# Kernel tuning notes

Measured on AMD Instinct MI355X. Metric: run time of the kernel, lower is better.

Reference implementation:

```python
import math
import jax
import jax.numpy as jnp
from jax import lax

D_MODEL = 1024
BATCH = 16
SEQ = 4096
DEPTH = 2

MEM_LEN = 256
N_EVEN = (DEPTH + 1) // 2
N_ODD = DEPTH // 2
NORM_EPS = 1e-6

RW_HEAD_DIM = 64
RW_DIM = D_MODEL // 2
RW_HEADS = RW_DIM // RW_HEAD_DIM
RW_DECAY_RANK = 64
RW_A_RANK = 64
RW_GATE_RANK = 128
RW_GN_EPS = 64e-5
RW_PROJ = 3 * RW_DIM + RW_DECAY_RANK + RW_A_RANK + RW_GATE_RANK

SSD_HEAD_DIM = 64
SSD_DIM = D_MODEL // 2
SSD_HEADS = SSD_DIM // SSD_HEAD_DIM
SSD_GROUPS = 2
SSD_STATE = 128
SSD_CONV = 3
SSD_CHUNK = 128
SSD_CONV_DIM = SSD_DIM + 2 * SSD_GROUPS * SSD_STATE
SSD_PROJ = SSD_DIM + SSD_CONV_DIM + SSD_HEADS

AB_PROJ = RW_PROJ + SSD_PROJ
AB_OUT = RW_DIM + SSD_DIM

HG_HEADS = 8
HG_KEY_DIM = 128
HG_VAL_DIM = D_MODEL // HG_HEADS
HG_KEY_WIDTH = HG_HEADS * HG_KEY_DIM
HG_VAL_WIDTH = HG_HEADS * HG_VAL_DIM
HG_CHUNK = 64
HG_PROJ = 3 * HG_KEY_WIDTH + 2 * HG_VAL_WIDTH

XA_HEADS = 4
XA_HEAD_DIM = D_MODEL // XA_HEADS
FFN_DIM = ((8 * D_MODEL + 3 * 256 - 1) // (3 * 256)) * 256


def rms_norm(x, gain):
    xf = x.astype(jnp.float32)
    y = xf * lax.rsqrt(jnp.mean(xf * xf, axis=-1, keepdims=True) + NORM_EPS)
    return (y * gain.astype(jnp.float32)).astype(x.dtype)


def flip_time(z):
    return jnp.flip(z, axis=1)


def centred_shift(z):
    prev = jnp.pad(z[:, :-1], ((0, 0), (1, 0), (0, 0)))
    nxt = jnp.pad(z[:, 1:], ((0, 0), (0, 1), (0, 0)))
    return 0.5 * (prev + nxt)


def centred_depthwise_conv(u, w, b):
    out = lax.conv_general_dilated(
        u, w[:, None, :].astype(u.dtype), window_strides=(1,),
        padding=[(SSD_CONV // 2, SSD_CONV // 2)],
        dimension_numbers=('NWC', 'WIO', 'NWC'), feature_group_count=u.shape[-1])
    return out + b.astype(u.dtype)


def rwkv7_scan(r, w, k, v, kk, a):
    nb, _, nh, n = r.shape

    def step(state, inp):
        r_t, w_t, k_t, v_t, kk_t, a_t = inp
        sa = jnp.einsum('bhvk,bhk->bhv', state, -kk_t)
        state = (state * w_t[:, :, None, :]
                 + sa[..., None] * (kk_t * a_t)[:, :, None, :]
                 + v_t[..., None] * k_t[:, :, None, :])
        return state, jnp.einsum('bhvk,bhk->bhv', state, r_t)

    xs = tuple(jnp.moveaxis(z, 1, 0) for z in (r, w, k, v, kk, a))
    _, out = lax.scan(step, jnp.zeros((nb, nh, n, n), jnp.float32), xs)
    return jnp.moveaxis(out, 0, 1)


def rwkv7_branch(p, w0, w2, a0, a2, g2, k_k, k_a, r_k, gn_w, gn_b):
    nb, t, _ = p.shape
    o1, o2, o3 = RW_DIM, 2 * RW_DIM, 3 * RW_DIM
    o4 = o3 + RW_DECAY_RANK
    o5 = o4 + RW_A_RANK
    r, k, v = p[..., :o1], p[..., o1:o2], p[..., o2:o3]
    wd, ad, gd = p[..., o3:o4], p[..., o4:o5], p[..., o5:]

    def heads(z):
        return z.reshape(nb, t, RW_HEADS, RW_HEAD_DIM)

    a = jax.nn.sigmoid(a0 + ad @ a2)
    g = jax.nn.sigmoid(gd) @ g2
    kk = heads(k * k_k)
    kk = kk / jnp.maximum(jnp.linalg.norm(kk, axis=-1, keepdims=True), 1e-12)
    k = k * (1.0 + (a - 1.0) * k_a)
    w_lora = jnp.tanh(wd)

    def decay(d):
        w = -jax.nn.softplus(-(w0[d] + w_lora @ w2[d])) - 0.5
        return heads(jnp.exp(-jnp.exp(w)))

    rh, kh, vh, ah = heads(r), heads(k), heads(v), heads(a)
    o_fwd = rwkv7_scan(rh, decay(0), kh, vh, kk, ah)
    o_bwd = flip_time(rwkv7_scan(flip_time(rh), flip_time(decay(1)), flip_time(kh),
                                 flip_time(vh), flip_time(kk), flip_time(ah)))
    o = o_fwd + o_bwd
    mu = jnp.mean(o, axis=-1, keepdims=True)
    var = jnp.mean(jnp.square(o - mu), axis=-1, keepdims=True)
    o = (o - mu) * lax.rsqrt(var + RW_GN_EPS)
    o = o * gn_w.reshape(RW_HEADS, RW_HEAD_DIM) + gn_b.reshape(RW_HEADS, RW_HEAD_DIM)
    o = o + jnp.sum(rh * kh * r_k, axis=-1, keepdims=True) * vh
    return o.reshape(nb, t, RW_DIM) * g


def ssd_chunked(xs, dt, a, bm, cm):
    nb, t = xs.shape[0], xs.shape[1]
    nc, L = t // SSD_CHUNK, SSD_CHUNK
    J = SSD_HEADS // SSD_GROUPS
    xdt = (xs * dt[..., None]).reshape(nb, nc, L, SSD_GROUPS, J, SSD_HEAD_DIM)
    la = (dt * a).reshape(nb, nc, L, SSD_GROUPS, J).transpose(0, 3, 4, 1, 2)
    bc = bm.reshape(nb, nc, L, SSD_GROUPS, SSD_STATE)
    cc = cm.reshape(nb, nc, L, SSD_GROUPS, SSD_STATE)
    cum = jnp.cumsum(la, axis=-1)
    tri = jnp.tril(jnp.ones((L, L), bool))
    decay = jnp.exp(jnp.where(tri, cum[..., :, None] - cum[..., None, :], -jnp.inf))
    scores = jnp.einsum('bclgn,bcsgn->bgcls', cc, bc)
    y_diag = jnp.einsum('bgjcls,bcsgjp->bclgjp', scores[:, :, None] * decay, xdt)
    states = jnp.einsum('bclgn,bgjcl,bclgjp->bcgjpn', bc, jnp.exp(cum[..., -1:] - cum), xdt)
    tot = jnp.pad(cum[..., -1], ((0, 0), (0, 0), (0, 0), (1, 0)))
    ctot = jnp.cumsum(tot, axis=-1)
    tri_c = jnp.tril(jnp.ones((nc + 1, nc + 1), bool))
    decay_c = jnp.exp(jnp.where(tri_c, ctot[..., :, None] - ctot[..., None, :], -jnp.inf))
    states = jnp.concatenate([jnp.zeros_like(states[:, :1]), states], axis=1)
    carried = jnp.einsum('bgjzc,bcgjpn->bzgjpn', decay_c, states)[:, :-1]
    y_off = jnp.einsum('bclgn,bcgjpn,bgjcl->bclgjp', cc, carried, jnp.exp(cum))
    return (y_diag + y_off).reshape(nb, t, SSD_HEADS, SSD_HEAD_DIM)


def ssd_branch(p, conv_w, conv_b, dt_bias, a_log, d_skip, norm_w):
    nb, t, _ = p.shape
    gn = SSD_GROUPS * SSD_STATE
    z = p[..., :SSD_DIM].astype(jnp.float32)
    xbc = p[..., SSD_DIM:SSD_DIM + SSD_CONV_DIM]
    dt_raw = p[..., SSD_DIM + SSD_CONV_DIM:].astype(jnp.float32)
    xbc = jax.nn.silu(centred_depthwise_conv(xbc, conv_w, conv_b)).astype(jnp.float32)
    xs = xbc[..., :SSD_DIM].reshape(nb, t, SSD_HEADS, SSD_HEAD_DIM)
    bm = xbc[..., SSD_DIM:SSD_DIM + gn].reshape(nb, t, SSD_GROUPS, SSD_STATE)
    cm = xbc[..., SSD_DIM + gn:].reshape(nb, t, SSD_GROUPS, SSD_STATE)
    dt_f = jax.nn.softplus(dt_raw + dt_bias[0])
    dt_b = jax.nn.softplus(dt_raw + dt_bias[1])
    y_f = ssd_chunked(xs, dt_f, -jnp.exp(a_log[0]), bm, cm)
    y_b = flip_time(ssd_chunked(flip_time(xs), flip_time(dt_b), -jnp.exp(a_log[1]),
                                flip_time(bm), flip_time(cm)))
    y = y_f + y_b + d_skip[:, None] * xs
    y = (y.reshape(nb, t, SSD_DIM) * jax.nn.silu(z)).reshape(nb, t, SSD_GROUPS, SSD_DIM // SSD_GROUPS)
    y = y * lax.rsqrt(jnp.mean(y * y, axis=-1, keepdims=True) + NORM_EPS)
    return y.reshape(nb, t, SSD_DIM) * norm_w


def rwkv_ssd_mixer(h, w_in, w_out, rw_mu, rw_w0, rw_w2, rw_a0, rw_a2, rw_g2, rw_k_k, rw_k_a,
                   rw_r_k, rw_gn_w, rw_gn_b, ssd_conv_w, ssd_conv_b, ssd_dt_bias, ssd_a_log,
                   ssd_d, ssd_norm_w):
    p = h @ w_in
    p_rw = p[..., :RW_PROJ].astype(jnp.float32)
    p_rw = p_rw + rw_mu * (centred_shift(p_rw) - p_rw)
    o_rw = rwkv7_branch(p_rw, rw_w0, rw_w2, rw_a0, rw_a2, rw_g2, rw_k_k, rw_k_a, rw_r_k,
                        rw_gn_w, rw_gn_b)
    o_ssd = ssd_branch(p[..., RW_PROJ:], ssd_conv_w, ssd_conv_b, ssd_dt_bias, ssd_a_log,
                       ssd_d, ssd_norm_w)
    o = jnp.concatenate([o_rw, o_ssd], axis=-1).astype(h.dtype)
    return o @ w_out


def gla_chunked(q, k, v, log_f):
    nb, t, nh, dk = q.shape
    dv = v.shape[-1]
    nc, L = t // HG_CHUNK, HG_CHUNK

    def to_chunks(z):
        return z.reshape(nb, nc, L, nh, z.shape[-1]).transpose(1, 0, 3, 2, 4)

    tri = jnp.tril(jnp.ones((L, L), bool))[..., None]

    def step(state, inp):
        qc, kc, vc, gc = inp
        bcum = jnp.cumsum(gc, axis=2)
        decay = jnp.exp(jnp.where(tri, bcum[:, :, :, None, :] - bcum[:, :, None, :, :], -jnp.inf))
        attn = jnp.einsum('bhld,bhlsd,bhsd->bhls', qc, decay, kc)
        out = (jnp.einsum('bhls,bhsv->bhlv', attn, vc)
               + jnp.einsum('bhld,bhdv->bhlv', qc * jnp.exp(bcum), state))
        last = bcum[:, :, -1:, :]
        state = (state * jnp.exp(bcum[:, :, -1, :])[..., None]
                 + jnp.einsum('bhsd,bhsv->bhdv', kc * jnp.exp(last - bcum), vc))
        return state, out

    xs = (to_chunks(q), to_chunks(k), to_chunks(v), to_chunks(log_f))
    _, out = lax.scan(step, jnp.zeros((nb, nh, dk, dv), jnp.float32), xs)
    return out.transpose(1, 0, 3, 2, 4).reshape(nb, t, nh, dv)


def hgrn2_mixer(h, w_in, w_out, norm_w, lb):
    nb, t, _ = h.shape
    kw, vw = HG_KEY_WIDTH, HG_VAL_WIDTH
    p = (h @ w_in).astype(jnp.float32)
    q, f_fwd, f_bwd = p[..., :kw], p[..., kw:2 * kw], p[..., 2 * kw:3 * kw]
    i, g = p[..., 3 * kw:3 * kw + vw], p[..., 3 * kw + vw:]

    def kheads(z):
        return z.reshape(nb, t, HG_HEADS, HG_KEY_DIM)

    def gates(f_raw):
        f = lb + (1.0 - lb) * jax.nn.sigmoid(f_raw)
        return kheads(1.0 - f), kheads(jnp.log(f))

    k_f, lf_f = gates(f_fwd)
    k_b, lf_b = gates(f_bwd)
    qh = kheads(q)
    ih = i.reshape(nb, t, HG_HEADS, HG_VAL_DIM)
    o = (gla_chunked(qh, k_f, ih, lf_f)
         + flip_time(gla_chunked(flip_time(qh), flip_time(k_b), flip_time(ih), flip_time(lf_b))))
    o = o * lax.rsqrt(jnp.mean(o * o, axis=-1, keepdims=True) + NORM_EPS)
    o = o * norm_w.reshape(HG_HEADS, HG_VAL_DIM)
    o = o.reshape(nb, t, vw) * jax.nn.silu(g)
    return o.astype(h.dtype) @ w_out


def memory_cross_attention(h, m, wq, wkv, wo):
    nb, t, _ = h.shape
    nm = m.shape[1]
# ... rest of the reference not shown
```

## Files before the change

### kernel.hip

```cpp
#include <hip/hip_runtime.h>
#include <hip/hip_cooperative_groups.h>
#include <cstdio>
#include <cstdint>
namespace cg = cooperative_groups;

#ifndef MK_COOP
#define MK_COOP 1
#endif

#define LAS __attribute__((address_space(3)))
typedef unsigned short bf16_t;
typedef short bf16x8 __attribute__((ext_vector_type(8)));
typedef float f32x4 __attribute__((ext_vector_type(4)));
typedef float f32x2 __attribute__((ext_vector_type(2)));
typedef unsigned u32x4 __attribute__((ext_vector_type(4)));
typedef unsigned u32x2 __attribute__((ext_vector_type(2)));

constexpr int NB = 16, SEQ = 4096, T = NB * SEQ, D = 1024;
constexpr int ABPAD = 3584, ABP = 3336;
constexpr int HGP = 5120;
constexpr int FFN = 2816;
constexpr int NPHASE = 23;

constexpr size_t MiB = 1u << 20;
constexpr size_t WS_WAB = 1 * MiB, WS_WABO = 8 * MiB, WS_WHG = 10 * MiB, WS_WHGO = 20 * MiB, WS_WQ = 22 * MiB, WS_WKV = 26 * MiB, WS_WO = 34 * MiB,
                 WS_WF1 = 38 * MiB, WS_WF2 = 60 * MiB, WS_G2T = 71 * MiB, WS_MEMN = 72 * MiB, WS_KMEM = 88 * MiB, WS_VT = 104 * MiB,
                 WS_PS = 120 * MiB, WS_H = 128 * MiB, WS_P = 256 * MiB, WS_PATT = 384 * MiB, WS_OMIX0 = 704 * MiB, WS_OMIX1 = 896 * MiB, WS_END = 1024 * MiB;
constexpr size_t DO_STATES = 0, DO_G = 128 * MiB, DO_SG = 192 * MiB, DO_BONUS = 208 * MiB, DO_TOT = 210 * MiB;

constexpr int LDS_BYTES = 151552;
constexpr int XLDS_OFF = 131072;

__device__ __forceinline__ unsigned f2bf(float f) { unsigned u = __builtin_bit_cast(unsigned, f); return (u + 0x7fffu + ((u >> 16) & 1u)) >> 16; }
__device__ __forceinline__ unsigned pk2(float lo, float hi) { return f2bf(lo) | (f2bf(hi) << 16); }
__device__ __forceinline__ float bf2f(unsigned short b) { return __builtin_bit_cast(float, (unsigned)b << 16); }
__device__ __forceinline__ float bflo(unsigned u) { return __builtin_bit_cast(float, u << 16); }
__device__ __forceinline__ float bfhi(unsigned u) { return __builtin_bit_cast(float, u & 0xffff0000u); }
__device__ __forceinline__ float frcp(float x) { return __builtin_amdgcn_rcpf(x); }
__device__ __forceinline__ float sigmoidf_(float x) { return frcp(1.0f + __expf(-x)); }
__device__ __forceinline__ float siluf_(float x) { return x * frcp(1.0f + __expf(-x)); }
__device__ __forceinline__ float wave_sum(float v) {
#pragma unroll
    for (int o = 1; o < 64; o <<= 1) v += __shfl_xor(v, o);
    return v;
}
// ... 269 lines not shown
    const float rs = rsqrtf(wave_sum(s) * (1.f / D) + 1e-6f);
    const f32x4* gr = (const f32x4*)gain + lane; u32x2* o8 = (u32x2*)orow + lane;
#pragma unroll
    for (int j = 0; j < 4; ++j) { const f32x4 g = gr[64 * j]; u32x2 w; w.x = pk2(v[j].x * rs * g.x, v[j].y * rs * g.y); w.y = pk2(v[j].z * rs * g.z, v[j].w * rs * g.w); o8[64 * j] = w; }
}
__device__ __forceinline__ void rms_rows_phase(const float* X, const float* gain, bf16_t* H, int nrows, int gw, int NGW, int lane) {
    for (int m = gw; m < nrows; m += NGW) rms_row_bf16(X + (size_t)m * D, gain, H + (size_t)m * D, lane);
}

__device__ __forceinline__ void rwkv_chain(LAS unsigned char* lds, int cid, const bf16_t* P0, const float* mu, const float* w0, const float* w2, const float* a0, const float* a2,
                                           const float* k_k, const float* k_a, const float* r_k, bf16_t* ORW, bf16_t* SG, float* BONUS) {
    const int tid = threadIdx.x, lane = tid & 63, wid = tid >> 6, fr = lane & 15, fq = lane >> 4;
    const int b = cid >> 4, h = (cid >> 1) & 7, dir = cid & 1;
    LAS float* rS = (LAS float*)(lds); LAS float* kS = (LAS float*)(lds + 8192); LAS float* vS = (LAS float*)(lds + 16384); LAS float* wS = (LAS float*)(lds + 24576);
    LAS float* nkS = (LAS float*)(lds + 32768); LAS float* bS = (LAS float*)(lds + 40960); LAS float* preA = (LAS float*)(lds + 49152); LAS float* preW = (LAS float*)(lds + 57344);
    LAS float* oS = (LAS float*)(lds + 106496); LAS bf16_t* adB = (LAS bf16_t*)(lds + 73728); LAS bf16_t* wdB = (LAS bf16_t*)(lds + 78336);
    LAS bf16_t* a2B = (LAS bf16_t*)(lds + 82944); LAS bf16_t* w2B = (LAS bf16_t*)(lds + 92160); LAS float* cst = (LAS float*)(lds + 101376);
    __syncthreads();
    for (int e = tid; e < 64 * 64; e += 512) { const int j = e & 63, r = e >> 6;
        a2B[j * 72 + r] = (bf16_t)f2bf(a2[r * 512 + h * 64 + j]); w2B[j * 72 + r] = (bf16_t)f2bf(w2[(dir * 64 + r) * 512 + h * 64 + j]); }
    if (tid < 64) { const int j = tid, c = h * 64 + j;
        cst[0 * 64 + j] = a0[c]; cst[1 * 64 + j] = w0[dir * 512 + c]; cst[2 * 64 + j] = k_k[c]; cst[3 * 64 + j] = k_a[c]; cst[4 * 64 + j] = r_k[c];
        cst[5 * 64 + j] = mu[c]; cst[6 * 64 + j] = mu[512 + c]; cst[7 * 64 + j] = mu[1024 + c]; cst[8 * 64 + j] = mu[1536 + j]; cst[9 * 64 + j] = mu[1600 + j];
        cst[10 * 64 + j] = (j < 16) ? mu[1664 + h * 16 + j] : 0.f; }
    f32x2 Sa0 = (f32x2){0.f, 0.f}, Sa1 = Sa0, Sb0 = Sa0, Sb1 = Sa0;
    const int rp2 = tid >> 4, part = tid & 15;
    __syncthreads();
    const bf16_t* Pb = P0 + (size_t)b * SEQ * ABPAD;
    unsigned rc[10], rpv[10], rnx[10]; unsigned short gcv = 0, gpv = 0, gnv = 0;
#define RW_IDX(i) const int grp = (i) >> 1; const int idx_ = tid + 512 * ((i) & 1); const int tok = idx_ >> 5, c2 = (idx_ & 31) * 2; \
                  const int gcol = (grp == 0 ? h * 64 : grp == 1 ? 512 + h * 64 : grp == 2 ? 1024 + h * 64 : grp == 3 ? 1536 : 1600) + c2;
#define RW_ISSUE(t0n) do { _Pragma("unroll") for (int i = 0; i < 10; ++i) { RW_IDX(i) const int t = (t0n) + tok; const bf16_t* p = Pb + (size_t)t * ABPAD + gcol; \
            rc[i] = *(const unsigned*)p; rpv[i] = (t > 0) ? *(const unsigned*)(p - ABPAD) : 0u; rnx[i] = (t < SEQ - 1) ? *(const unsigned*)(p + ABPAD) : 0u; } \
        if (dir == 0) { const int tok = tid >> 4, c = tid & 15, t = (t0n) + tok; const bf16_t* p = Pb + (size_t)t * ABPAD + 1664 + h * 16 + c; \
            gcv = *p; gpv = (t > 0) ? *(p - ABPAD) : (unsigned short)0; gnv = (t < SEQ - 1) ? *(p + ABPAD) : (unsigned short)0; } } while (0)
    RW_ISSUE(dir ? 127 * 32 : 0);
    for (int cc = 0; cc < 128; ++cc) {
        const int t0 = dir ? (127 - cc) * 32 : cc * 32;
#pragma unroll
        for (int i = 0; i < 10; ++i) { RW_IDX(i) (void)gcol;
            const unsigned cur = rc[i], prv = rpv[i], nxt = rnx[i];
            const float m0 = cst[(5 + grp) * 64 + c2], m1 = cst[(5 + grp) * 64 + c2 + 1];
            const float c0 = bflo(cur), c1 = bfhi(cur);
            const float x0 = c0 + m0 * (0.5f * (bflo(prv) + bflo(nxt)) - c0), x1 = c1 + m1 * (0.5f * (bfhi(prv) + bfhi(nxt)) - c1);
            if (grp == 0) { *(LAS f32x2*)(rS + tok * 64 + c2) = (f32x2){x0, x1}; }
            else if (grp == 1) { *(LAS f32x2*)(kS + tok * 64 + c2) = (f32x2){x0, x1}; }
            else if (grp == 2) { *(LAS f32x2*)(vS + tok * 64 + c2) = (f32x2){x0, x1}; }
            else if (grp == 3) { const float e0 = __expf(2.f * x0), e1 = __expf(2.f * x1); *(LAS unsigned*)(wdB + tok * 72 + c2) = pk2(1.f - 2.f * frcp(e0 + 1.f), 1.f - 2.f * frcp(e1 + 1.f)); }
            else { *(LAS unsigned*)(adB + tok * 72 + c2) = pk2(x0, x1); }
        }
        if (dir == 0) {
            const int tok = tid >> 4, c = tid & 15, t = t0 + tok;
            const float cur = bf2f(gcv), prv = bf2f(gpv), nxt = bf2f(gnv);
            const float x = cur + cst[10 * 64 + c] * (0.5f * (prv + nxt) - cur);
            SG[((size_t)b * SEQ + t) * 128 + h * 16 + c] = (bf16_t)f2bf(sigmoidf_(x));
        }
        __syncthreads();
        if (cc + 1 < 128) { const int t0n = dir ? (126 - cc) * 32 : (cc + 1) * 32; RW_ISSUE(t0n); }
        { const int mat = wid >> 2, ntile = wid & 3; const LAS bf16_t* Aop = mat ? wdB : adB; const LAS bf16_t* Bop = mat ? w2B : a2B; LAS float* pre = mat ? preW : preA;
#pragma unroll
          for (int mt = 0; mt < 2; ++mt) { f32x4 acc = (f32x4){0.f, 0.f, 0.f, 0.f};
#pragma unroll
              for (int ks = 0; ks < 2; ++ks) acc = mfma16(ldsfrag(Bop, 72, ntile * 16, ks * 32, fr, fq), ldsfrag(Aop, 72, mt * 16, ks * 32, fr, fq), acc);
              *(LAS f32x4*)(pre + (mt * 16 + fr) * 64 + ntile * 16 + fq * 4) = acc; } }
        __syncthreads();
        { const int tok = tid >> 4, c0 = (tid & 15) * 4; float kkr[4], av[4], kp[4], wv[4]; float ss = 0.f, bon = 0.f;
#pragma unroll
          for (int i = 0; i < 4; ++i) { const int c = c0 + i, ix = tok * 64 + c;
              const float a = sigmoidf_(cst[c] + preA[ix]); const float sg = sigmoidf_(cst[64 + c] + preW[ix]);
              wv[i] = __expf(-0.60653065971f * sg);
              const float kraw = kS[ix]; kkr[i] = kraw * cst[128 + c]; ss += kkr[i] * kkr[i];
              kp[i] = kraw * (1.0f + (a - 1.0f) * cst[192 + c]); av[i] = a; bon += rS[ix] * kp[i] * cst[256 + c]; }
          ss += dppf<0xB1>(ss); bon += dppf<0xB1>(bon); ss += dppf<0x4E>(ss); bon += dppf<0x4E>(bon);
          ss += dppf<0x141>(ss); bon += dppf<0x141>(bon); ss += dppf<0x140>(ss); bon += dppf<0x140>(bon);
          const float inv = frcp(fmaxf(__builtin_amdgcn_sqrtf(ss), 1e-12f));
          f32x4 o_nk, o_b, o_k, o_w;
#pragma unroll
          for (int i = 0; i < 4; ++i) { const float kk = kkr[i] * inv; o_nk[i] = -kk; o_b[i] = kk * av[i]; o_k[i] = kp[i]; o_w[i] = wv[i]; }
          *(LAS f32x4*)(nkS + tok * 64 + c0) = o_nk; *(LAS f32x4*)(bS + tok * 64 + c0) = o_b; *(LAS f32x4*)(kS + tok * 64 + c0) = o_k; *(LAS f32x4*)(wS + tok * 64 + c0) = o_w;
          if (dir == 0 && (tid & 15) == 0) BONUS[((size_t)b * SEQ + t0 + tok) * 8 + h] = bon; }
        __syncthreads();
#pragma unroll 4
        for (int s = 0; s < 32; ++s) {
            const int tt = dir ? 31 - s : s; const int o4 = tt * 64 + part * 4;
            const f32x4 wv = *(const LAS f32x4*)(wS + o4), nv = *(const LAS f32x4*)(nkS + o4), bv = *(const LAS f32x4*)(bS + o4), kv = *(const LAS f32x4*)(kS + o4), rv = *(const LAS f32x4*)(rS + o4);
            const f32x2 vv = *(const LAS f32x2*)(vS + tt * 64 + 2 * rp2);
            const f32x2 w0 = (f32x2){wv[0], wv[1]}, w1 = (f32x2){wv[2], wv[3]}, n0 = (f32x2){nv[0], nv[1]}, n1 = (f32x2){nv[2], nv[3]};
            const f32x2 b0 = (f32x2){bv[0], bv[1]}, b1 = (f32x2){bv[2], bv[3]}, k0 = (f32x2){kv[0], kv[1]}, k1 = (f32x2){kv[2], kv[3]}, r0 = (f32x2){rv[0], rv[1]}, r1 = (f32x2){rv[2], rv[3]};
            const f32x2 pa = Sa0 * n0 + Sa1 * n1, pb = Sb0 * n0 + Sb1 * n1;
            float saA = pa.x + pa.y, saB = pb.x + pb.y;
            saA += dppf<0xB1>(saA); saB += dppf<0xB1>(saB); saA += dppf<0x4E>(saA); saB += dppf<0x4E>(saB);
            saA += dppf<0x141>(saA); saB += dppf<0x141>(saB); saA += dppf<0x140>(saA); saB += dppf<0x140>(saB);
            const f32x2 sA = (f32x2){saA, saA}, sB = (f32x2){saB, saB}, vA = (f32x2){vv.x, vv.x}, vB = (f32x2){vv.y, vv.y};
            Sa0 = Sa0 * w0 + (b0 * sA + k0 * vA); Sa1 = Sa1 * w1 + (b1 * sA + k1 * vA);
            Sb0 = Sb0 * w0 + (b0 * sB + k0 * vB); Sb1 = Sb1 * w1 + (b1 * sB + k1 * vB);
            const f32x2 qa = Sa0 * r0 + Sa1 * r1, qb = Sb0 * r0 + Sb1 * r1;
            float oA = qa.x + qa.y, oB = qb.x + qb.y;
            oA += dppf<0xB1>(oA); oB += dppf<0xB1>(oB); oA += dppf<0x4E>(oA); oB += dppf<0x4E>(oB);
            if ((part & 3) == 0) *(LAS f32x2*)(oS + (part >> 2) * 2048 + tt * 64 + 2 * rp2) = (f32x2){oA, oB};
        }
        __syncthreads();
        { const int tok = tid >> 4, c0 = (tid & 15) * 4; const f32x4 o = (*(const LAS f32x4*)(oS + tok * 64 + c0) + *(const LAS f32x4*)(oS + 2048 + tok * 64 + c0)) + (*(const LAS f32x4*)(oS + 4096 + tok * 64 + c0) + *(const LAS f32x4*)(oS + 6144 + tok * 64 + c0));
          u32x2 w; w.x = pk2(o[0], o[1]); w.y = pk2(o[2], o[3]);
          *(u32x2*)(ORW + (size_t)dir * T * 512 + ((size_t)b * SEQ + t0 + tok) * 512 + h * 64 + c0) = w; }
    }
#undef RW_IDX
#undef RW_ISSUE
    __syncthreads();
}

__device__ __forceinline__ void rwkv_combine(const bf16_t* P0, const bf16_t* ORW, const float* BONUS, const bf16_t* G, const float* mu, const float* gn_w, const float* gn_b, bf16_t* OMIX, int gw, int NGW, int lane) {
    const int c0 = lane * 8, head = lane >> 3;
    float muv[8], gw8[8], gb8[8];
#pragma unroll
    for (int i = 0; i < 8; ++i) { muv[i] = mu[1024 + c0 + i]; gw8[i] = gn_w[c0 + i]; gb8[i] = gn_b[c0 + i]; }
    for (int tk = gw; tk < T; tk += NGW) {
        const int t = tk & (SEQ - 1);
        const u32x4 uf = *(const u32x4*)(ORW + (size_t)tk * 512 + c0), ub = *(const u32x4*)(ORW + (size_t)T * 512 + (size_t)tk * 512 + c0);
        float o[8];
#pragma unroll
        for (int i = 0; i < 4; ++i) { o[2 * i] = bflo(uf[i]) + bflo(ub[i]); o[2 * i + 1] = bfhi(uf[i]) + bfhi(ub[i]); }
        float s = 0.f;
// ... 96 lines not shown
                o.z = pk2(bflo(raw.z) * s1[0], bfhi(raw.z) * s1[1]); o.w = pk2(bflo(raw.w) * s1[2], bfhi(raw.w) * s1[3]);
                afr[mt] = __builtin_bit_cast(bf16x8, o); }
#pragma unroll
            for (int nt = 0; nt < 8; ++nt) { const bf16x8 bfr = ldsfrag(BT, SLD, nt * 16, k0, fr, fq);
#pragma unroll
                for (int mt = 0; mt < 2; ++mt) acc[mt][nt] = mfma16(bfr, afr[mt], acc[mt][nt]); }
        }
        bf16_t* dst = STATES + (((size_t)(b * 32 + c) * 2 + d) * 8 + g * 4 + j) * 8192;
#pragma unroll
        for (int mt = 0; mt < 2; ++mt) { const int p = (w & 1) * 32 + mt * 16 + fr;
#pragma unroll
            for (int nt = 0; nt < 8; ++nt) { u32x2 o; o.x = pk2(acc[mt][nt][0], acc[mt][nt][1]); o.y = pk2(acc[mt][nt][2], acc[mt][nt][3]);
                *(u32x2*)(dst + p * 128 + nt * 16 + fq * 4) = o; } }
    }
}
__device__ __forceinline__ void ssd_s2(bf16_t* STATES, const float* TOT, int gtid, int NGT) {
    for (int it = gtid; it < 16 * 2 * 8 * 1024; it += NGT) {
        const int e8 = it & 1023, head = (it >> 10) & 7, d = (it >> 13) & 1, b = it >> 14;
        float run[8];
#pragma unroll
        for (int i = 0; i < 8; ++i) run[i] = 0.f;
#pragma unroll 8
        for (int cc = 0; cc < 32; ++cc) {
            const int c = d ? 31 - cc : cc; const size_t sidx = ((size_t)(b * 32 + c) * 2 + d) * 8 + head;
            u32x4* p = (u32x4*)(STATES + sidx * 8192 + e8 * 8); const u32x4 loc = *p; const float dec = __expf(TOT[sidx]);
            u32x4 o; o.x = pk2(run[0], run[1]); o.y = pk2(run[2], run[3]); o.z = pk2(run[4], run[5]); o.w = pk2(run[6], run[7]); *p = o;
#pragma unroll
            for (int i = 0; i < 4; ++i) { run[2 * i] = run[2 * i] * dec + bflo(loc[i]); run[2 * i + 1] = run[2 * i + 1] * dec + bfhi(loc[i]); }
        }
    }
}
__device__ __forceinline__ void ssd_s3_unit(LAS unsigned char* lds, int unit, const bf16_t* P0, const float* cw, const float* cb, const float* dt_bias, const float* a_log, const float* dskip, const float* norm_w,
                                            const bf16_t* STATES, bf16_t* OMIX) {
    const int tid = threadIdx.x, lane = tid & 63, w = tid >> 6, fr = lane & 15, fq = lane >> 4;
    const int g = unit & 1, c = (unit >> 1) & 31, b = unit >> 6, t0 = c * 128;
    LAS bf16_t* CS = (LAS bf16_t*)lds; LAS bf16_t* BS = (LAS bf16_t*)(lds + 34816); LAS bf16_t* XT = (LAS bf16_t*)(lds + 69632);
    LAS float* dtS = (LAS float*)(lds + 139264); LAS float* cumS = (LAS float*)(lds + 143360); LAS float* totS = (LAS float*)(lds + 147456);
    const bf16_t* Pb = P0 + (size_t)b * SEQ * ABPAD;
    __syncthreads();
    ssd_conv8<4, false>(BS, (tid & 15) * 8, 512 + g * 128 + (tid & 15) * 8, (tid >> 4) * 4, Pb, t0, cw, cb);
    ssd_conv8<4, false>(CS, (tid & 15) * 8, 768 + g * 128 + (tid & 15) * 8, (tid >> 4) * 4, Pb, t0, cw, cb);
    ssd_conv8<8, true>(XT, (tid & 31) * 8, g * 256 + (tid & 31) * 8, (tid >> 5) * 8, Pb, t0, cw, cb);
    ssd_dt_cum(dtS, cumS, totS, Pb + (size_t)t0 * ABPAD, g, w, lane, dt_bias, a_log);
// ... 310 lines not shown
#define DUP_RWKV 0
#endif
#ifndef DUP_S1
#define DUP_S1 0
#endif
        for (int r2 = 0; r2 <= DUP_RWKV; ++r2)
        for (int cid = bx; cid < 256; cid += G)
            rwkv_chain(lds, cid, P, INP(5), INP(6), INP(7), INP(8), INP(9), INP(11), INP(12), INP(13), H, SG, BONUS);
        for (int r2 = 0; r2 <= DUP_S1; ++r2)
        for (int u = bx; u < 1024; u += G) ssd_s1_unit(lds, u, P, INP(16), INP(17), INP(18), INP(19), STATES, TOT);
        __syncthreads();
    }
    SEAM(2);
    PHASE(3) {
        { int k128 = 128; asm volatile("" : "+s"(k128)); pg8::Gemm g = pg8::make_gemm(SG, G2T, T, 512, k128, 128, 128); pg8::EpiBf16 E{GG, 512, 1.0f, nullptr}; RUN_GEMM(pg8::EpiBf16, true, g, E); }
        { LOCAL_IDS ssd_s2(STATES, TOT, bx * 512 + tid, G * 512); }
    }
    SEAM(3);
    PHASE(4) {
#ifndef DUP_S3
#define DUP_S3 0
#endif
        for (int r2 = 0; r2 <= DUP_S3; ++r2)
        for (int u = bx; u < 1024; u += G) ssd_s3_unit(lds, u, P, INP(16), INP(17), INP(18), INP(19), INP(20), INP(21), STATES, OMIX0);
        __syncthreads();
        { LOCAL_IDS rwkv_combine(P, H, BONUS, GG, INP(5), INP(14), INP(15), OMIX0, gw, NGW, lane); }
    }
    SEAM(4);
    PHASE(5) { pg8::Gemm g = pg8::make_gemm(OMIX0, WABO, T, 1024, 1024, 1024, 1024); pg8::EpiResidH E{x, out, H, PSB, 1024}; RUN_GEMM(pg8::EpiResidH, true, g, E); }
    SEAM(5);

#define ATTN_FFN(base, L, LASTEPI) \
    PHASE(base) { pg8::Gemm g = pg8::make_gemm(H, WQ + (size_t)(L) * D * D, T, 1024, 1024, 1024, 1024); pg8::EpiBf16 E{P, 1024, 0.0625f, PSB}; RUN_GEMM(pg8::EpiBf16, true, g, E); } \
    SEAM(base); \
    PHASE(base + 1) { pg8::Gemm g = pg8::make_gemm(P, KMEM + (size_t)(L) * 4096 * D, SEQ, 256, 256, 1024, 1024); g.nZ = 64; g.zdiv = 4; \
        g.sAo = (long)SEQ * D; g.sAi = 256; g.sBo = 256L * D; g.sBi = 256; g.sCo = (long)SEQ * D; g.sCi = 256; pg8::EpiSoftmax E{PATT, 1024}; RUN_GEMM(pg8::EpiSoftmax, true, g, E); } \
    SEAM(base + 1); \
    PHASE(base + 2) { pg8::Gemm g = pg8::make_gemm(PATT, VT + (size_t)(L) * 4096 * D, SEQ, 256, 256, 1024, 4096); g.nZ = 64; g.zdiv = 4; \
        g.sAo = (long)SEQ * D; g.sAi = 256; g.sBo = 256; g.sBi = 256L * 4096; g.sCo = (long)SEQ * D; g.sCi = 256; pg8::EpiBf16 E{P, 1024, 1.0f, nullptr}; RUN_GEMM(pg8::EpiBf16, true, g, E); } \
    SEAM(base + 2); \
    PHASE(base + 3) { pg8::Gemm g = pg8::make_gemm(P, WO + (size_t)(L) * D * D, T, 1024, 1024, 1024, 1024); pg8::EpiResidH E{out, out, H, PSB, 1024}; RUN_GEMM(pg8::EpiResidH, true, g, E); } \
    SEAM(base + 3); \
    PHASE(base + 4) { pg8::Gemm g = pg8::make_gemm(H, WF1 + (size_t)(L) * D * 2 * FFN, T, 2 * FFN, 1024, 1024, 1024); pg8::EpiSwiglu E{P, FFN, PSB}; RUN_GEMM(pg8::EpiSwiglu, true, g, E); } \
    SEAM(base + 4); \
    PHASE(base + 5) { pg8::Gemm g = pg8::make_gemm(P, WF2 + (size_t)(L) * FFN * D, T, 1024, FFN, FFN, FFN); LASTEPI } \
    SEAM(base + 5);

    ATTN_FFN(6, 0, pg8::EpiResidH E{out COMMA out COMMA H COMMA PSB COMMA 1024}; RUN_GEMM(pg8::EpiResidH, true, g, E);)

    PHASE(12) { pg8::Gemm g = pg8::make_gemm(H, WHG, T, HGP, 1024, 1024, 1024); pg8::EpiBf16 E{P, HGP, 1.0f, PSB}; RUN_GEMM(pg8::EpiBf16, true, g, E); }
    SEAM(12);
    PHASE(13) {
#ifdef DUP_HGRN
        for (int cid = bx; cid < 256; cid += G) hgrn_chain(lds, cid, P, INP(25), OMIX0, 1024, 0, 0);
        grid.sync();
#endif
        for (int cid = bx; cid < 256; cid += G) hgrn_chain(lds, cid, P, INP(25), P, HGP, 1024, 1024); }
    SEAM(13);
    PHASE(14) { LOCAL_IDS hgrn_combine(P, INP(24), OMIX1, gw, NGW, lane); }
    SEAM(14);
    PHASE(15) { pg8::Gemm g = pg8::make_gemm(OMIX1, WHGO, T, 1024, 1024, 1024, 1024); pg8::EpiResidH E{out, out, H, PSB, 1024}; RUN_GEMM(pg8::EpiResidH, true, g, E); }
    SEAM(15);

    ATTN_FFN(16, 1, pg8::EpiResid E{out COMMA out COMMA 1024}; RUN_GEMM(pg8::EpiResid, true, g, E);)

    PHASE(22) { LOCAL_IDS
        const float* fg = INP(34);
        for (int m = gw; m < T; m += NGW) { f32x4* xr = (f32x4*)(out + (size_t)m * D) + lane; f32x4 v[4]; float s = 0.f;
#pragma unroll
// ... 38 lines not shown
```

Baseline: 7.673 ms.

## Convert RWKV-7 per-token scan to chunked MFMA formulation with cumulative decay

The RWKV-7 recurrence, previously a sequential 32-step per-token loop with DPP reductions inside each 32-token chunk, now uses a chunked matrix formulation. The chunk computes log-decay prefix sums, builds decay-scaled A/B/K/R tiles, forms masked intra-chunk products with MFMA, runs a small triangular solve for the diag-plus-low-rank correction, and carries a bf16 state between chunks. This is meant to move the serial scan onto matrix cores, at the cost of more LDS, bf16 rounding of the state and exp(-cum) overflow risk. It also simplifies the prefetch address arithmetic, and changes the SSD carry pass to batch its loads and write carries to a separate buffer rather than updating in place.

```diff
diff --git a/kernel.hip b/kernel.hip
--- a/kernel.hip
+++ b/kernel.hip
@@ -28,7 +28,7 @@
                  WS_PS = 120 * MiB, WS_H = 128 * MiB, WS_P = 256 * MiB, WS_PATT = 384 * MiB, WS_OMIX0 = 704 * MiB, WS_OMIX1 = 896 * MiB, WS_END = 1024 * MiB;
 constexpr size_t DO_STATES = 0, DO_G = 128 * MiB, DO_SG = 192 * MiB, DO_BONUS = 208 * MiB, DO_TOT = 210 * MiB;
 
-constexpr int LDS_BYTES = 151552;
+constexpr int LDS_BYTES = 163840;
 constexpr int XLDS_OFF = 131072;
 
 __device__ __forceinline__ unsigned f2bf(float f) { unsigned u = __builtin_bit_cast(unsigned, f); return (u + 0x7fffu + ((u >> 16) & 1u)) >> 16; }
@@ -328,29 +328,44 @@
     const int b = cid >> 4, h = (cid >> 1) & 7, dir = cid & 1;
     LAS float* rS = (LAS float*)(lds); LAS float* kS = (LAS float*)(lds + 8192); LAS float* vS = (LAS float*)(lds + 16384); LAS float* wS = (LAS float*)(lds + 24576);
     LAS float* nkS = (LAS float*)(lds + 32768); LAS float* bS = (LAS float*)(lds + 40960); LAS float* preA = (LAS float*)(lds + 49152); LAS float* preW = (LAS float*)(lds + 57344);
-    LAS float* oS = (LAS float*)(lds + 106496); LAS bf16_t* adB = (LAS bf16_t*)(lds + 73728); LAS bf16_t* wdB = (LAS bf16_t*)(lds + 78336);
-    LAS bf16_t* a2B = (LAS bf16_t*)(lds + 82944); LAS bf16_t* w2B = (LAS bf16_t*)(lds + 92160); LAS float* cst = (LAS float*)(lds + 101376);
+    LAS bf16_t* adB = (LAS bf16_t*)(lds + 65536); LAS bf16_t* wdB = (LAS bf16_t*)(lds + 70144);
+    LAS bf16_t* a2B = (LAS bf16_t*)(lds + 74752); LAS bf16_t* w2B = (LAS bf16_t*)(lds + 83968); LAS float* cst = (LAS float*)(lds + 93184);
+    LAS bf16_t* At = (LAS bf16_t*)(lds + 97280); LAS bf16_t* Bt = (LAS bf16_t*)(lds + 101888); LAS bf16_t* Kt = (LAS bf16_t*)(lds + 106496); LAS bf16_t* Rt = (LAS bf16_t*)(lds + 111104);
+    LAS bf16_t* BtT = (LAS bf16_t*)(lds + 115712); LAS bf16_t* KtT = (LAS bf16_t*)(lds + 120832); LAS bf16_t* VT = (LAS bf16_t*)(lds + 125952); LAS bf16_t* S0b = (LAS bf16_t*)(lds + 131072);
+    LAS float* NT4 = (LAS float*)(lds + 140288); LAS bf16_t* NakT = (LAS bf16_t*)(lds + 146432); LAS bf16_t* MbrT = (LAS bf16_t*)(lds + 148992); LAS bf16_t* MkrT = (LAS bf16_t*)(lds + 151552);
+    LAS float* gL = (LAS float*)(lds + 154112);
+    LAS float* WS = preA;
+    LAS bf16_t* Ub = (LAS bf16_t*)preW;
+#define RW_IDS int tid_o = threadIdx.x; asm volatile("" : "+v"(tid_o)); const int tid = tid_o, lane = tid & 63, wid = __builtin_amdgcn_readfirstlane(tid >> 6), fr = lane & 15, fq = lane >> 4, vt = wid >> 1, tt2 = wid & 1; (void)lane; (void)wid; (void)fr; (void)fq; (void)vt; (void)tt2;
     __syncthreads();
     for (int e = tid; e < 64 * 64; e += 512) { const int j = e & 63, r = e >> 6;
         a2B[j * 72 + r] = (bf16_t)f2bf(a2[r * 512 + h * 64 + j]); w2B[j * 72 + r] = (bf16_t)f2bf(w2[(dir * 64 + r) * 512 + h * 64 + j]); }
+    for (int e = tid; e < 64 * 72 / 2; e += 512) ((LAS unsigned*)S0b)[e] = 0u;
     if (tid < 64) { const int j = tid, c = h * 64 + j;
         cst[0 * 64 + j] = a0[c]; cst[1 * 64 + j] = w0[dir * 512 + c]; cst[2 * 64 + j] = k_k[c]; cst[3 * 64 + j] = k_a[c]; cst[4 * 64 + j] = r_k[c];
         cst[5 * 64 + j] = mu[c]; cst[6 * 64 + j] = mu[512 + c]; cst[7 * 64 + j] = mu[1024 + c]; cst[8 * 64 + j] = mu[1536 + j]; cst[9 * 64 + j] = mu[1600 + j];
         cst[10 * 64 + j] = (j < 16) ? mu[1664 + h * 16 + j] : 0.f; }
-    f32x2 Sa0 = (f32x2){0.f, 0.f}, Sa1 = Sa0, Sb0 = Sa0, Sb1 = Sa0;
-    const int rp2 = tid >> 4, part = tid & 15;
+    const int vt = wid >> 1, tt2 = wid & 1;
+    f32x4 st[2]; st[0] = (f32x4){0.f, 0.f, 0.f, 0.f}; st[1] = st[0];
     __syncthreads();
     const bf16_t* Pb = P0 + (size_t)b * SEQ * ABPAD;
     unsigned rc[10], rpv[10], rnx[10]; unsigned short gcv = 0, gpv = 0, gnv = 0;
 #define RW_IDX(i) const int grp = (i) >> 1; const int idx_ = tid + 512 * ((i) & 1); const int tok = idx_ >> 5, c2 = (idx_ & 31) * 2; \
                   const int gcol = (grp == 0 ? h * 64 : grp == 1 ? 512 + h * 64 : grp == 2 ? 1024 + h * 64 : grp == 3 ? 1536 : 1600) + c2;
-#define RW_ISSUE(t0n) do { _Pragma("unroll") for (int i = 0; i < 10; ++i) { RW_IDX(i) const int t = (t0n) + tok; const bf16_t* p = Pb + (size_t)t * ABPAD + gcol; \
-            rc[i] = *(const unsigned*)p; rpv[i] = (t > 0) ? *(const unsigned*)(p - ABPAD) : 0u; rnx[i] = (t < SEQ - 1) ? *(const unsigned*)(p + ABPAD) : 0u; } \
-        if (dir == 0) { const int tok = tid >> 4, c = tid & 15, t = (t0n) + tok; const bf16_t* p = Pb + (size_t)t * ABPAD + 1664 + h * 16 + c; \
-            gcv = *p; gpv = (t > 0) ? *(p - ABPAD) : (unsigned short)0; gnv = (t < SEQ - 1) ? *(p + ABPAD) : (unsigned short)0; } } while (0)
+    const unsigned voff = (unsigned)((((int)threadIdx.x >> 5) * ABPAD + ((int)threadIdx.x & 31) * 2) * 2);
+#define RW_CG(g) ((g) == 0 ? h * 128 : (g) == 1 ? 1024 + h * 128 : (g) == 2 ? 2048 + h * 128 : (g) == 3 ? 3072 : 3200)
+#define RW_ISSUE(t0n) do { const char* bp_ = (const char*)(Pb + (size_t)(t0n) * ABPAD); const bool first_ = ((t0n) == 0) && (tid < 32), last_ = ((t0n) == SEQ - 32) && (tid >= 480); \
+        _Pragma("unroll") for (int i = 0; i < 10; ++i) { const char* p = bp_ + (RW_CG(i >> 1) + (i & 1) * 16 * ABPAD * 2) + voff; \
+            rc[i] = *(const unsigned*)p; \
+            if ((i & 1) == 0) { const unsigned v_ = *(const unsigned*)(p - (first_ ? 0 : ABPAD * 2)); rpv[i] = first_ ? 0u : v_; rnx[i] = *(const unsigned*)(p + ABPAD * 2); } \
+            else { const unsigned v_ = *(const unsigned*)(p + (last_ ? 0 : ABPAD * 2)); rnx[i] = last_ ? 0u : v_; rpv[i] = *(const unsigned*)(p - ABPAD * 2); } } \
+        if (dir == 0) { const bool fg_ = ((t0n) == 0) && (tid < 16), lg_ = ((t0n) == SEQ - 32) && (tid >= 496); \
+            const bf16_t* p = (const bf16_t*)bp_ + (size_t)(tid >> 4) * ABPAD + 1664 + h * 16 + (tid & 15); \
+            gcv = *p; { const unsigned short v_ = *(p - (fg_ ? 0 : ABPAD)); gpv = fg_ ? (unsigned short)0 : v_; } { const unsigned short v_ = *(p + (lg_ ? 0 : ABPAD)); gnv = lg_ ? (unsigned short)0 : v_; } } } while (0)
     RW_ISSUE(dir ? 127 * 32 : 0);
     for (int cc = 0; cc < 128; ++cc) {
         const int t0 = dir ? (127 - cc) * 32 : cc * 32;
+        { RW_IDS
 #pragma unroll
         for (int i = 0; i < 10; ++i) { RW_IDX(i) (void)gcol;
             const unsigned cur = rc[i], prv = rpv[i], nxt = rnx[i];
@@ -368,21 +383,21 @@
             const float cur = bf2f(gcv), prv = bf2f(gpv), nxt = bf2f(gnv);
             const float x = cur + cst[10 * 64 + c] * (0.5f * (prv + nxt) - cur);
             SG[((size_t)b * SEQ + t) * 128 + h * 16 + c] = (bf16_t)f2bf(sigmoidf_(x));
-        }
-        __syncthreads();
-        if (cc + 1 < 128) { const int t0n = dir ? (126 - cc) * 32 : (cc + 1) * 32; RW_ISSUE(t0n); }
-        { const int mat = wid >> 2, ntile = wid & 3; const LAS bf16_t* Aop = mat ? wdB : adB; const LAS bf16_t* Bop = mat ? w2B : a2B; LAS float* pre = mat ? preW : preA;
+        } }
+        __syncthreads();
+        if (cc + 1 < 128) { RW_IDS const int t0n = dir ? (126 - cc) * 32 : (cc + 1) * 32; RW_ISSUE(t0n); }
+        { RW_IDS const int mat = wid >> 2, ntile = wid & 3; const LAS bf16_t* Aop = mat ? wdB : adB; const LAS bf16_t* Bop = mat ? w2B : a2B; LAS float* pre = mat ? preW : preA;
 #pragma unroll
           for (int mt = 0; mt < 2; ++mt) { f32x4 acc = (f32x4){0.f, 0.f, 0.f, 0.f};
 #pragma unroll
               for (int ks = 0; ks < 2; ++ks) acc = mfma16(ldsfrag(Bop, 72, ntile * 16, ks * 32, fr, fq), ldsfrag(Aop, 72, mt * 16, ks * 32, fr, fq), acc);
               *(LAS f32x4*)(pre + (mt * 16 + fr) * 64 + ntile * 16 + fq * 4) = acc; } }
         __syncthreads();
-        { const int tok = tid >> 4, c0 = (tid & 15) * 4; float kkr[4], av[4], kp[4], wv[4]; float ss = 0.f, bon = 0.f;
+        { RW_IDS const int tok = tid >> 4, c0 = (tid & 15) * 4; float kkr[4], av[4], kp[4], wv[4]; float ss = 0.f, bon = 0.f;
 #pragma unroll
           for (int i = 0; i < 4; ++i) { const int c = c0 + i, ix = tok * 64 + c;
               const float a = sigmoidf_(cst[c] + preA[ix]); const float sg = sigmoidf_(cst[64 + c] + preW[ix]);
-              wv[i] = __expf(-0.60653065971f * sg);
+              wv[i] = -0.60653065971f * sg;
               const float kraw = kS[ix]; kkr[i] = kraw * cst[128 + c]; ss += kkr[i] * kkr[i];
               kp[i] = kraw * (1.0f + (a - 1.0f) * cst[192 + c]); av[i] = a; bon += rS[ix] * kp[i] * cst[256 + c]; }
           ss += dppf<0xB1>(ss); bon += dppf<0xB1>(bon); ss += dppf<0x4E>(ss); bon += dppf<0x4E>(bon);
@@ -394,32 +409,80 @@
           *(LAS f32x4*)(nkS + tok * 64 + c0) = o_nk; *(LAS f32x4*)(bS + tok * 64 + c0) = o_b; *(LAS f32x4*)(kS + tok * 64 + c0) = o_k; *(LAS f32x4*)(wS + tok * 64 + c0) = o_w;
           if (dir == 0 && (tid & 15) == 0) BONUS[((size_t)b * SEQ + t0 + tok) * 8 + h] = bon; }
         __syncthreads();
-#pragma unroll 4
-        for (int s = 0; s < 32; ++s) {
-            const int tt = dir ? 31 - s : s; const int o4 = tt * 64 + part * 4;
-            const f32x4 wv = *(const LAS f32x4*)(wS + o4), nv = *(const LAS f32x4*)(nkS + o4), bv = *(const LAS f32x4*)(bS + o4), kv = *(const LAS f32x4*)(kS + o4), rv = *(const LAS f32x4*)(rS + o4);
-            const f32x2 vv = *(const LAS f32x2*)(vS + tt * 64 + 2 * rp2);
-            const f32x2 w0 = (f32x2){wv[0], wv[1]}, w1 = (f32x2){wv[2], wv[3]}, n0 = (f32x2){nv[0], nv[1]}, n1 = (f32x2){nv[2], nv[3]};
-            const f32x2 b0 = (f32x2){bv[0], bv[1]}, b1 = (f32x2){bv[2], bv[3]}, k0 = (f32x2){kv[0], kv[1]}, k1 = (f32x2){kv[2], kv[3]}, r0 = (f32x2){rv[0], rv[1]}, r1 = (f32x2){rv[2], rv[3]};
-            const f32x2 pa = Sa0 * n0 + Sa1 * n1, pb = Sb0 * n0 + Sb1 * n1;
-            float saA = pa.x + pa.y, saB = pb.x + pb.y;
-            saA += dppf<0xB1>(saA); saB += dppf<0xB1>(saB); saA += dppf<0x4E>(saA); saB += dppf<0x4E>(saB);
-            saA += dppf<0x141>(saA); saB += dppf<0x141>(saB); saA += dppf<0x140>(saA); saB += dppf<0x140>(saB);
-            const f32x2 sA = (f32x2){saA, saA}, sB = (f32x2){saB, saB}, vA = (f32x2){vv.x, vv.x}, vB = (f32x2){vv.y, vv.y};
-            Sa0 = Sa0 * w0 + (b0 * sA + k0 * vA); Sa1 = Sa1 * w1 + (b1 * sA + k1 * vA);
-            Sb0 = Sb0 * w0 + (b0 * sB + k0 * vB); Sb1 = Sb1 * w1 + (b1 * sB + k1 * vB);
-            const f32x2 qa = Sa0 * r0 + Sa1 * r1, qb = Sb0 * r0 + Sb1 * r1;
-            float oA = qa.x + qa.y, oB = qb.x + qb.y;
-            oA += dppf<0xB1>(oA); oB += dppf<0xB1>(oB); oA += dppf<0x4E>(oA); oB += dppf<0x4E>(oB);
-            if ((part & 3) == 0) *(LAS f32x2*)(oS + (part >> 2) * 2048 + tt * 64 + 2 * rp2) = (f32x2){oA, oB};
-        }
-        __syncthreads();
-        { const int tok = tid >> 4, c0 = (tid & 15) * 4; const f32x4 o = (*(const LAS f32x4*)(oS + tok * 64 + c0) + *(const LAS f32x4*)(oS + 2048 + tok * 64 + c0)) + (*(const LAS f32x4*)(oS + 4096 + tok * 64 + c0) + *(const LAS f32x4*)(oS + 6144 + tok * 64 + c0));
-          u32x2 w; w.x = pk2(o[0], o[1]); w.y = pk2(o[2], o[3]);
-          *(u32x2*)(ORW + (size_t)dir * T * 512 + ((size_t)b * SEQ + t0 + tok) * 512 + h * 64 + c0) = w; }
+        { RW_IDS if (tid < 64) { float lw[32];
+#pragma unroll
+            for (int s = 0; s < 32; ++s) lw[s] = wS[(dir ? 31 - s : s) * 64 + tid];
+#pragma unroll
+            for (int s = 1; s < 32; ++s) lw[s] += lw[s - 1];
+#pragma unroll
+            for (int s = 0; s < 32; ++s) wS[(dir ? 31 - s : s) * 64 + tid] = lw[s]; } }
+        __syncthreads();
+        { RW_IDS const int s = tid >> 4, c0 = (tid & 15) * 4; const int tok = dir ? 31 - s : s, tokp = dir ? tok + 1 : tok - 1;
+          const f32x4 cum = *(const LAS f32x4*)(wS + tok * 64 + c0); f32x4 cump = (f32x4){0.f, 0.f, 0.f, 0.f}; if (s > 0) cump = *(const LAS f32x4*)(wS + tokp * 64 + c0);
+          const f32x4 nk4 = *(const LAS f32x4*)(nkS + tok * 64 + c0), b4 = *(const LAS f32x4*)(bS + tok * 64 + c0), k4 = *(const LAS f32x4*)(kS + tok * 64 + c0), r4 = *(const LAS f32x4*)(rS + tok * 64 + c0), v4 = *(const LAS f32x4*)(vS + tok * 64 + c0);
+          float ta[4], tb[4], tk[4], tr[4];
+#pragma unroll
+          for (int i = 0; i < 4; ++i) { const float g = __expf(cum[i]), gp = __expf(cump[i]), ig = __expf(-cum[i]);
+              ta[i] = nk4[i] * gp; tb[i] = b4[i] * ig; tk[i] = k4[i] * ig; tr[i] = r4[i] * g;
+              BtT[(c0 + i) * 40 + s] = (bf16_t)f2bf(tb[i]); KtT[(c0 + i) * 40 + s] = (bf16_t)f2bf(tk[i]); VT[(c0 + i) * 40 + s] = (bf16_t)f2bf(v4[i]);
+              if (s == 31) gL[c0 + i] = g; }
+          u32x2 w; w.x = pk2(ta[0], ta[1]); w.y = pk2(ta[2], ta[3]); *(LAS u32x2*)(At + s * 72 + c0) = w;
+          w.x = pk2(tb[0], tb[1]); w.y = pk2(tb[2], tb[3]); *(LAS u32x2*)(Bt + s * 72 + c0) = w;
+          w.x = pk2(tk[0], tk[1]); w.y = pk2(tk[2], tk[3]); *(LAS u32x2*)(Kt + s * 72 + c0) = w;
+          w.x = pk2(tr[0], tr[1]); w.y = pk2(tr[2], tr[3]); *(LAS u32x2*)(Rt + s * 72 + c0) = w; }
+        __syncthreads();
+        { RW_IDS const int mat = wid >> 1, mt = wid & 1; const LAS bf16_t* Aop = (mat < 2) ? At : Rt; const LAS bf16_t* Bop = (mat & 1) ? Kt : Bt;
+#pragma unroll
+          for (int nt = 0; nt < 2; ++nt) { f32x4 acc = (f32x4){0.f, 0.f, 0.f, 0.f};
+#pragma unroll
+              for (int ks = 0; ks < 2; ++ks) acc = mfma16(ldsfrag(Bop, 72, nt * 16, ks * 32, fr, fq), ldsfrag(Aop, 72, mt * 16, ks * 32, fr, fq), acc);
+              const int srow = mt * 16 + fr;
+#pragma unroll
+              for (int e = 0; e < 4; ++e) { const int i = nt * 16 + fq * 4 + e; const bool keep = (mat < 2) ? (i < srow) : (i <= srow); if (!keep) acc[e] = 0.f; }
+              if (mat == 0) {
+#pragma unroll
+                  for (int e = 0; e < 4; ++e) NT4[e * 384 + srow * 12 + nt * 4 + fq] = acc[e]; }
+              else { LAS bf16_t* X = (mat == 1) ? NakT : (mat == 2) ? MbrT : MkrT; u32x2 o; o.x = pk2(acc[0], acc[1]); o.y = pk2(acc[2], acc[3]); *(LAS u32x2*)(X + srow * 40 + nt * 16 + fq * 4) = o; } } }
+        __syncthreads();
+        f32x4 oacc = (f32x4){0.f, 0.f, 0.f, 0.f};
+        { RW_IDS f32x4 wacc = (f32x4){0.f, 0.f, 0.f, 0.f};
+#pragma unroll
+          for (int ks = 0; ks < 2; ++ks) { const bf16x8 sf = ldsfrag(S0b, 72, vt * 16, ks * 32, fr, fq);
+              wacc = mfma16(ldsfrag(At, 72, tt2 * 16, ks * 32, fr, fq), sf, wacc); oacc = mfma16(ldsfrag(Rt, 72, tt2 * 16, ks * 32, fr, fq), sf, oacc); }
+          const bf16x8 vf = ldsfrag(VT, 40, vt * 16, 0, fr, fq);
+          wacc = mfma16(ldsfrag(NakT, 40, tt2 * 16, 0, fr, fq), vf, wacc); oacc = mfma16(ldsfrag(MkrT, 40, tt2 * 16, 0, fr, fq), vf, oacc);
+#pragma unroll
+          for (int n2 = 0; n2 < 2; ++n2) st[n2] = mfma16(ldsfrag(KtT, 40, (tt2 * 2 + n2) * 16, 0, fr, fq), vf, st[n2]);
+#pragma unroll
+          for (int e = 0; e < 4; ++e) WS[(tt2 * 16 + fq * 4 + e) * 64 + vt * 16 + fr] = wacc[e]; }
+        __syncthreads();
+        { RW_IDS if (wid < 4) { const int v = wid * 16 + (lane >> 2), p = lane & 3; const LAS float* NTp = NT4 + p * 384; float u[8];
+#pragma unroll
+            for (int j = 0; j < 8; ++j) u[j] = 0.f;
+#pragma unroll
+            for (int t = 0; t < 32; ++t) { float q0 = (p == 0) ? WS[t * 64 + v] : 0.f, q1 = 0.f;
+#pragma unroll
+                for (int j4 = 0; j4 < ((t + 3) / 4 + 3) / 4; ++j4) { const f32x4 nv = *(const LAS f32x4*)(NTp + t * 12 + j4 * 4);
+                    q0 += u[j4 * 4] * nv[0]; q1 += u[j4 * 4 + 1] * nv[1]; q0 += u[j4 * 4 + 2] * nv[2]; q1 += u[j4 * 4 + 3] * nv[3]; }
+                float q = q0 + q1; q += dppf<0xB1>(q); q += dppf<0x4E>(q);
+                u[t >> 2] = ((t & 3) == p) ? q : u[t >> 2]; asm volatile("" ::: "memory"); }
+#pragma unroll
+            for (int j = 0; j < 8; ++j) Ub[v * 40 + 4 * j + p] = (bf16_t)f2bf(u[j]); } }
+        __syncthreads();
+        { RW_IDS const bf16x8 uf = ldsfrag(Ub, 40, vt * 16, 0, fr, fq);
+          oacc = mfma16(ldsfrag(MbrT, 40, tt2 * 16, 0, fr, fq), uf, oacc);
+#pragma unroll
+          for (int e = 0; e < 4; ++e) { const int sidx = tt2 * 16 + fq * 4 + e, tok = dir ? 31 - sidx : sidx;
+              ORW[(size_t)dir * T * 512 + ((size_t)b * SEQ + t0 + tok) * 512 + h * 64 + vt * 16 + fr] = (bf16_t)f2bf(oacc[e]); }
+#pragma unroll
+          for (int n2 = 0; n2 < 2; ++n2) { const int kt = tt2 * 2 + n2; st[n2] = mfma16(ldsfrag(BtT, 40, kt * 16, 0, fr, fq), uf, st[n2]);
+              const f32x4 gl = *(const LAS f32x4*)(gL + kt * 16 + fq * 4); st[n2] = st[n2] * gl;
+              u32x2 o; o.x = pk2(st[n2][0], st[n2][1]); o.y = pk2(st[n2][2], st[n2][3]); *(LAS u32x2*)(S0b + (vt * 16 + fr) * 72 + kt * 16 + fq * 4) = o; } }
     }
 #undef RW_IDX
 #undef RW_ISSUE
+#undef RW_IDS
+#undef RW_CG
     __syncthreads();
 }
 
@@ -546,19 +609,24 @@
                 *(u32x2*)(dst + p * 128 + nt * 16 + fq * 4) = o; } }
     }
 }
-__device__ __forceinline__ void ssd_s2(bf16_t* STATES, const float* TOT, int gtid, int NGT) {
+__device__ __forceinline__ void ssd_s2(const bf16_t* __restrict__ STATES, bf16_t* __restrict__ CARR, const float* __restrict__ TOT, int gtid, int NGT) {
     for (int it = gtid; it < 16 * 2 * 8 * 1024; it += NGT) {
         const int e8 = it & 1023, head = (it >> 10) & 7, d = (it >> 13) & 1, b = it >> 14;
         float run[8];
 #pragma unroll
         for (int i = 0; i < 8; ++i) run[i] = 0.f;
-#pragma unroll 8
-        for (int cc = 0; cc < 32; ++cc) {
-            const int c = d ? 31 - cc : cc; const size_t sidx = ((size_t)(b * 32 + c) * 2 + d) * 8 + head;
-            u32x4* p = (u32x4*)(STATES + sidx * 8192 + e8 * 8); const u32x4 loc = *p; const float dec = __expf(TOT[sidx]);
-            u32x4 o; o.x = pk2(run[0], run[1]); o.y = pk2(run[2], run[3]); o.z = pk2(run[4], run[5]); o.w = pk2(run[6], run[7]); *p = o;
-#pragma unroll
-            for (int i = 0; i < 4; ++i) { run[2 * i] = run[2 * i] * dec + bflo(loc[i]); run[2 * i + 1] = run[2 * i + 1] * dec + bfhi(loc[i]); }
+#pragma unroll 1
+        for (int c8 = 0; c8 < 32; c8 += 8) {
+            u32x4 loc[8]; float dec[8];
+#pragma unroll
+            for (int q = 0; q < 8; ++q) { const int cc = c8 + q, c = d ? 31 - cc : cc; const size_t sidx = ((size_t)(b * 32 + c) * 2 + d) * 8 + head;
+                loc[q] = *(const u32x4*)(STATES + sidx * 8192 + e8 * 8); dec[q] = TOT[sidx]; }
+#pragma unroll
+            for (int q = 0; q < 8; ++q) { const int cc = c8 + q, c = d ? 31 - cc : cc; const size_t sidx = ((size_t)(b * 32 + c) * 2 + d) * 8 + head;
+                u32x4 o; o.x = pk2(run[0], run[1]); o.y = pk2(run[2], run[3]); o.z = pk2(run[4], run[5]); o.w = pk2(run[6], run[7]); *(u32x4*)(CARR + sidx * 8192 + e8 * 8) = o;
+                const float dq = __expf(dec[q]);
+#pragma unroll
+                for (int i = 0; i < 4; ++i) { run[2 * i] = run[2 * i] * dq + bflo(loc[q][i]); run[2 * i + 1] = run[2 * i + 1] * dq + bfhi(loc[q][i]); } }
         }
     }
 }
@@ -899,7 +967,7 @@
     SEAM(2);
     PHASE(3) {
         { int k128 = 128; asm volatile("" : "+s"(k128)); pg8::Gemm g = pg8::make_gemm(SG, G2T, T, 512, k128, 128, 128); pg8::EpiBf16 E{GG, 512, 1.0f, nullptr}; RUN_GEMM(pg8::EpiBf16, true, g, E); }
-        { LOCAL_IDS ssd_s2(STATES, TOT, bx * 512 + tid, G * 512); }
+        { LOCAL_IDS ssd_s2(STATES, OMIX1, TOT, bx * 512 + tid, G * 512); }
     }
     SEAM(3);
     PHASE(4) {
@@ -907,7 +975,7 @@
 #define DUP_S3 0
 #endif
         for (int r2 = 0; r2 <= DUP_S3; ++r2)
-        for (int u = bx; u < 1024; u += G) ssd_s3_unit(lds, u, P, INP(16), INP(17), INP(18), INP(19), INP(20), INP(21), STATES, OMIX0);
+        for (int u = bx; u < 1024; u += G) ssd_s3_unit(lds, u, P, INP(16), INP(17), INP(18), INP(19), INP(20), INP(21), OMIX1, OMIX0);
         __syncthreads();
         { LOCAL_IDS rwkv_combine(P, H, BONUS, GG, INP(5), INP(14), INP(15), OMIX0, gw, NGW, lane); }
     }
@@ -937,7 +1005,7 @@
     SEAM(12);
     PHASE(13) {
 #ifdef DUP_HGRN
-        for (int cid = bx; cid < 256; cid += G) hgrn_chain(lds, cid, P, INP(25), OMIX0, 1024, 0, 0);
+        for (int cid = bx; cid < 256; cid += G) hgrn_chain(lds, cid, P, INP(25), OMIX1, 1024, 0, 0);
         grid.sync();
 #endif
         for (int cid = bx; cid < 256; cid += G) hgrn_chain(lds, cid, P, INP(25), P, HGP, 1024, 1024); }
```

New measurement: 7.355 ms. -4.1%, faster.
